# Optimization experiments

Measured on AMD Instinct MI355X. Metric: run time of the kernel, lower is better.

The kernel has to match this reference:

```python
import math
import jax
import jax.numpy as jnp
from jax import lax

D_MODEL = 2048
BATCH = 1
SEQ = 16384
DEPTH = 4

GRID_W = 64
CTX_LEN = 256
N_EVEN = (DEPTH + 1) // 2
N_ODD = DEPTH // 2

A_HEADS = 8
A_QK_DIM = 64
A_V_DIM = 2 * A_QK_DIM
A_QKV = A_HEADS * 2 * A_QK_DIM
B_HEADS = 8
B_HEAD_DIM = 128
B_QKV = B_HEADS * B_HEAD_DIM
WIN_R = 8
WIN_C = 16
S5_CH = 512
S5_GROUP = 16
S5_GROUPS = S5_CH // S5_GROUP
S5_STATE = 64
RET_HEADS = 12
RET_HEAD_DIM = 128
RET_WIDTH = RET_HEADS * RET_HEAD_DIM
RET_CHUNK = 128
EVEN_IN = 3 * A_QKV + 3 * B_QKV
EVEN_OUT = A_HEADS * A_V_DIM + B_QKV
ODD_IN = S5_CH + 4 * RET_WIDTH
ODD_OUT = S5_CH + RET_WIDTH
D_FF = -(-8 * D_MODEL // (3 * 256)) * 256

Q_BLOCK = 128
ROPE_BASE = 10000.0
EPS = 1e-6
NEG_INF = -1e30
F32 = jnp.float32


def rms_norm(x, w=None):
    xf = x.astype(F32)
    y = xf * lax.rsqrt(jnp.mean(xf * xf, axis=-1, keepdims=True) + EPS)
    if w is not None:
        y = y * w.astype(F32)
    return y.astype(x.dtype)


def modulate(h, shift, scale):
    return h * (1.0 + scale) + shift


def split_cols(t, sizes):
    outs, start = [], 0
    for s in sizes:
        outs.append(t[..., start:start + s])
        start += s
    return outs


def swiglu(h, w13, w2):
    a, b = jnp.split(h @ w13, 2, axis=-1)
    return (jax.nn.silu(a) * b) @ w2


def axial_rope_tables(n_tokens, dim):
    n_freq = dim // 4
    freq = ROPE_BASE ** (-jnp.arange(n_freq, dtype=F32) / n_freq)
    t = jnp.arange(n_tokens)
    row = (t // GRID_W).astype(F32)
    col = (t % GRID_W).astype(F32)
    ang = jnp.stack([row[:, None] * freq, col[:, None] * freq], axis=1)
    ang = jnp.broadcast_to(ang[:, :, None, :], (n_tokens, 2, 2, n_freq)).reshape(n_tokens, dim)
    return jnp.cos(ang), jnp.sin(ang)


def apply_axial_rope(x, cos, sin):
    shp = x.shape
    xr = x.reshape(shp[:-1] + (2, 2, shp[-1] // 4))
    rot = jnp.stack([-xr[..., 1, :], xr[..., 0, :]], axis=-2).reshape(shp)
    return (x * cos + rot * sin).astype(x.dtype)


def diff_attention(q1, q2, k1, k2, v, lam):
    b, h, nq, dqk = q1.shape
    nb = nq // Q_BLOCK
    scale = dqk ** -0.5

    def to_blocks(q):
        return jnp.moveaxis(q.reshape(b, h, nb, Q_BLOCK, dqk), 2, 0)

    def one_block(qs):
        qa, qb = qs
        s1 = jnp.einsum('bhqd,bhkd->bhqk', qa, k1).astype(F32) * scale
        s2 = jnp.einsum('bhqd,bhkd->bhqk', qb, k2).astype(F32) * scale
        p = jax.nn.softmax(s1, axis=-1) - lam * jax.nn.softmax(s2, axis=-1)
        return jnp.einsum('bhqk,bhkd->bhqd', p.astype(v.dtype), v)

    o = lax.map(one_block, (to_blocks(q1), to_blocks(q2)))
    return jnp.moveaxis(o, 0, 2).reshape(b, h, nq, v.shape[-1])


def softmax_attention(q, k, v):
    s = jnp.einsum('bhqd,bhkd->bhqk', q, k).astype(F32) * (q.shape[-1] ** -0.5)
    return jnp.einsum('bhqk,bhkd->bhqd', jax.nn.softmax(s, axis=-1).astype(v.dtype), v)


def neighborhood_attention(q, k, v, k_ctx, v_ctx, rpb):
    bsz, nh, n, dh = q.shape
    rows = n // GRID_W
    wr = min(WIN_R, rows)
    scale = dh ** -0.5
    qg = q.reshape(bsz, nh, rows, GRID_W, dh)
    kg = k.reshape(bsz, nh, rows, GRID_W, dh)
    vg = v.reshape(bsz, nh, rows, GRID_W, dh)
    r = jnp.arange(rows)
    r0 = jnp.clip(r - wr // 2, 0, rows - wr)
    ridx = r0[:, None] + jnp.arange(wr)[None, :]
    kw = kg[:, :, ridx].reshape(bsz, nh, rows, wr * GRID_W, dh)
    vw = vg[:, :, ridx].reshape(bsz, nh, rows, wr * GRID_W, dh)
    j = jnp.arange(GRID_W)
    c0 = jnp.clip(j - WIN_C // 2, 0, GRID_W - WIN_C)
    col_ok = (j[None, :] >= c0[:, None]) & (j[None, :] < c0[:, None] + WIN_C)
    col_ok = jnp.broadcast_to(col_ok[:, None, :], (GRID_W, wr, GRID_W)).reshape(GRID_W, wr * GRID_W)
    drow = ridx - r[:, None] + (WIN_R - 1)
    dcol = jnp.clip(j[None, :] - j[:, None] + (WIN_C - 1), 0, 2 * WIN_C - 2)
    bias = rpb.astype(F32)[:, drow][:, :, :, dcol]
    bias = bias.transpose(0, 1, 3, 2, 4).reshape(nh, rows, GRID_W, wr * GRID_W)
    s_loc = jnp.einsum('bhrqd,bhrkd->bhrqk', qg, kw).astype(F32) * scale + bias
    s_loc = jnp.where(col_ok, s_loc, NEG_INF)
    s_ctx = jnp.einsum('bhrqd,bhkd->bhrqk', qg, k_ctx).astype(F32) * scale
    p = jax.nn.softmax(jnp.concatenate([s_loc, s_ctx], axis=-1), axis=-1).astype(v.dtype)
    n_loc = wr * GRID_W
    o = (jnp.einsum('bhrqk,bhrkd->bhrqd', p[..., :n_loc], vw)
         + jnp.einsum('bhrqk,bhkd->bhrqd', p[..., n_loc:], v_ctx))
    return o.reshape(bsz, nh, n, dh)


def even_mixer(h, hc, w_in, w_out, lq1, lk1, lq2, lk2, subln_w, rpb, lambda_init,
               rope_cos, rope_sin, compute_ctx):
    sizes = [A_QKV] * 3 + [B_QKV] * 3
    qa, ka, va, qb, kb, vb = split_cols(h @ w_in, sizes)
    qac, kac, vac, qbc, kbc, vbc = split_cols(hc @ w_in, sizes)

    def a_qk(t):
        return t.reshape(t.shape[0], t.shape[1], A_HEADS, 2, A_QK_DIM).transpose(0, 2, 3, 1, 4)

    def heads(t, nh):
        return t.reshape(t.shape[0], t.shape[1], nh, -1).transpose(0, 2, 1, 3)

    def merge(o):
        return o.transpose(0, 2, 1, 3).reshape(o.shape[0], o.shape[2], -1)

    def a_out(o):
        return merge(rms_norm(o, subln_w) * (1.0 - lambda_init))

    lam = (jnp.exp(jnp.sum(lq1.astype(F32) * lk1.astype(F32)))
           - jnp.exp(jnp.sum(lq2.astype(F32) * lk2.astype(F32))) + lambda_init)
    q_a = apply_axial_rope(a_qk(qa), rope_cos, rope_sin)
    k_a = apply_axial_rope(a_qk(ka), rope_cos, rope_sin)
    q_ac, k_ac, v_ac = a_qk(qac), a_qk(kac), heads(vac, A_HEADS)
    k1 = jnp.concatenate([k_ac[:, :, 0], k_a[:, :, 0]], axis=2)
    k2 = jnp.concatenate([k_ac[:, :, 1], k_a[:, :, 1]], axis=2)
    v_all = jnp.concatenate([v_ac, heads(va, A_HEADS)], axis=2)
    o_a = a_out(diff_attention(q_a[:, :, 0], q_a[:, :, 1], k1, k2, v_all, lam))
    k_bc, v_bc = heads(kbc, B_HEADS), heads(vbc, B_HEADS)
    o_b = merge(neighborhood_attention(heads(qb, B_HEADS), heads(kb, B_HEADS), heads(vb, B_HEADS),
                                       k_bc, v_bc, rpb))
    y = jnp.concatenate([o_a, o_b], axis=-1).astype(h.dtype) @ w_out
    if not compute_ctx:
        return y, None
    o_ac = a_out(diff_attention(q_ac[:, :, 0], q_ac[:, :, 1], k_ac[:, :, 0], k_ac[:, :, 1], v_ac, lam))
    o_bc = merge(softmax_attention(heads(qbc, B_HEADS), k_bc, v_bc))
    yc = jnp.concatenate([o_ac, o_bc], axis=-1).astype(hc.dtype) @ w_out
    return y, yc


def s5_discretize(lam_re, lam_im, b_re, b_im, log_step):
    lr, li = lam_re.astype(F32), lam_im.astype(F32)
    dt = jnp.exp(log_step.astype(F32))[:, None]
    mag = jnp.exp(lr * dt)
    ar, ai = mag * jnp.cos(li * dt), mag * jnp.sin(li * dt)
    den = lr * lr + li * li
    nr, ni = ar - 1.0, ai
    fr = (nr * lr + ni * li) / den
    fi = (ni * lr - nr * li) / den
    br_, bi_ = b_re.astype(F32), b_im.astype(F32)
    bbr = fr[..., None] * br_ - fi[..., None] * bi_
    bbi = fr[..., None] * bi_ + fi[..., None] * br_
    return ar, ai, bbr, bbi


def _linear_recurrence_op(e1, e2):
    a1r, a1i, b1r, b1i = e1
    a2r, a2i, b2r, b2i = e2
    return (a1r * a2r - a1i * a2i, a1r * a2i + a1i * a2r,
            a2r * b1r - a2i * b1i + b2r, a2r * b1i + a2i * b1r + b2i)


def s5_scan(u, ar, ai, bbr, bbi, h0, reverse):
    xr = jnp.einsum('bngc,gpc->bngp', u, bbr)
    xi = jnp.einsum('bngc,gpc->bngp', u, bbi)
    if h0 is not None:
        h0r, h0i = h0
        pos = -1 if reverse else 0
        xr = xr.at[:, pos].add(ar * h0r - ai * h0i)
        xi = xi.at[:, pos].add(ar * h0i + ai * h0r)
    a_r = jnp.broadcast_to(ar, xr.shape)
    a_i = jnp.broadcast_to(ai, xr.shape)
    _, _, hr, hi = lax.associative_scan(_linear_recurrence_op, (a_r, a_i, xr, xi), axis=1, reverse=reverse)
    return hr, hi


def s5_readout(hr, hi, c_re, c_im):
    return jnp.einsum('bngp,gcp->bngc', hr, c_re) - jnp.einsum('bngp,gcp->bngc', hi, c_im)


def s5_glu(y, w_glu):
    y = jax.nn.gelu(y.reshape(y.shape[0], y.shape[1], S5_CH))
    return y * jax.nn.sigmoid(y @ w_glu.astype(F32))


def s5_mixer(u, uc, lam_re, lam_im, b_re, b_im, c_re, c_im, log_step, d_skip, w_glu, compute_ctx):
    def groups(t):
        return t.astype(F32).reshape(t.shape[0], t.shape[1], S5_GROUPS, S5_GROUP)

    ug, ucg = groups(u), groups(uc)
    d = d_skip.astype(F32).reshape(S5_GROUPS, S5_GROUP)
    y = ug * d
    yc = ucg * d if compute_ctx else None
    for direction, reverse in ((0, False), (1, True)):
        ar, ai, bbr, bbi = s5_discretize(lam_re[direction], lam_im[direction], b_re[direction],
                                         b_im[direction], log_step[direction])
        cr, ci = c_re[direction].astype(F32), c_im[direction].astype(F32)
        hcr, hci = s5_scan(ucg, ar, ai, bbr, bbi, None, reverse)
        end = 0 if reverse else -1
        hr, hi = s5_scan(ug, ar, ai, bbr, bbi, (hcr[:, end], hci[:, end]), reverse)
        y = y + s5_readout(hr, hi, cr, ci)
        if compute_ctx:
            yc = yc + s5_readout(hcr, hci, cr, ci)
    out = s5_glu(y, w_glu).astype(u.dtype)
    if not compute_ctx:
        return out, None
    return out, s5_glu(yc, w_glu).astype(uc.dtype)


def retention_chunkwise(q, k, v, log_g, s0):
    b, h, n, d = q.shape
    nc = n // RET_CHUNK
    idx = jnp.arange(RET_CHUNK, dtype=F32)
    diff = idx[:, None] - idx[None, :]
    intra = jnp.where(diff >= 0, jnp.exp(log_g[:, None, None] * jnp.maximum(diff, 0.0)), 0.0)
    q_dec = jnp.exp(log_g[:, None] * (idx + 1.0))[:, :, None]
    k_dec = jnp.exp(log_g[:, None] * (RET_CHUNK - 1.0 - idx))[:, :, None]
    c_dec = jnp.exp(log_g * RET_CHUNK)[:, None, None]

    def chunks(t):
        return jnp.moveaxis(t.reshape(b, h, nc, RET_CHUNK, t.shape[-1]), 2, 0)
# ... rest of the reference not shown
```

## Files before the change

kernel.hip:

```cpp
#include <hip/hip_runtime.h>
#include <cstdio>
#include <cstdint>

#define LAS __attribute__((address_space(3)))
#define GAS __attribute__((address_space(1)))
typedef unsigned short bf16_t;
typedef short bf16x8 __attribute__((ext_vector_type(8)));
typedef short s16x4 __attribute__((ext_vector_type(4)));
typedef float f32x2 __attribute__((ext_vector_type(2)));
typedef float f32x4 __attribute__((ext_vector_type(4)));
typedef float f32x16 __attribute__((ext_vector_type(16)));
typedef unsigned u32x2 __attribute__((ext_vector_type(2)));
typedef unsigned u32x4 __attribute__((ext_vector_type(4)));

typedef _Float16 h16;
typedef _Float16 h16x8 __attribute__((ext_vector_type(8)));
typedef _Float16 h16x4 __attribute__((ext_vector_type(4)));
typedef float f32x8 __attribute__((ext_vector_type(8)));
__device__ __forceinline__ void ld8h(const h16* p, f32x4& a, f32x4& b) { const h16x8 h = *(const h16x8*)p; const f32x8 f = __builtin_convertvector(h, f32x8); a = (f32x4){f[0], f[1], f[2], f[3]}; b = (f32x4){f[4], f[5], f[6], f[7]}; }
__device__ __forceinline__ void st8h(h16* p, const f32x4 a, const f32x4 b) { const f32x8 f = {a.x, a.y, a.z, a.w, b.x, b.y, b.z, b.w}; *(h16x8*)p = __builtin_convertvector(f, h16x8); }
constexpr int DM = 2048, SEQ = 16384, NCTX = 256, NT = SEQ + NCTX;
constexpr int DFF = 5632, LDP = 6144;
constexpr int NIN_E = 6144, NIN_O = 6656;
constexpr float LOG2E = 1.4426950408889634f;
// ... 420 lines not shown
#define PVK(L, H) (bf16x8){L[0], L[1], L[2], L[3], H[0], H[1], H[2], H[3]}
__device__ __forceinline__ void v_mma4(f32x16& od, const VFrag& f, bf16x8 pa0, bf16x8 pa1, bf16x8 pa2, bf16x8 pa3) {
  od = __builtin_amdgcn_mfma_f32_32x32x16_bf16(pa0, PVK(f.l0, f.h0), od, 0, 0, 0);
  od = __builtin_amdgcn_mfma_f32_32x32x16_bf16(pa1, PVK(f.l1, f.h1), od, 0, 0, 0);
  od = __builtin_amdgcn_mfma_f32_32x32x16_bf16(pa2, PVK(f.l2, f.h2), od, 0, 0, 0);
  od = __builtin_amdgcn_mfma_f32_32x32x16_bf16(pa3, PVK(f.l3, f.h3), od, 0, 0, 0);
}
__device__ __forceinline__ void pv_d0(f32x16* o, int vb, bf16x8 pa0, bf16x8 pa1, bf16x8 pa2, bf16x8 pa3) {
  VFrag fa, fb;
  v_load8<0>(fa, vb); v_load8<1>(fb, vb);
  asm volatile("s_waitcnt lgkmcnt(8)" ::: "memory"); SBAR();
  v_mma4(o[0], fa, pa0, pa1, pa2, pa3); SBAR();
  v_load8<2>(fa, vb);
  asm volatile("s_waitcnt lgkmcnt(8)" ::: "memory"); SBAR();
  v_mma4(o[1], fb, pa0, pa1, pa2, pa3); SBAR();
  v_load8<3>(fb, vb);
  asm volatile("s_waitcnt lgkmcnt(8)" ::: "memory"); SBAR();
  v_mma4(o[2], fa, pa0, pa1, pa2, pa3);
  asm volatile("s_waitcnt lgkmcnt(0)" ::: "memory"); SBAR();
  v_mma4(o[3], fb, pa0, pa1, pa2, pa3);
}

#define EX4(B_) do { px[(B_)] = __builtin_amdgcn_exp2f(px[(B_)]); px[(B_) + 1] = __builtin_amdgcn_exp2f(px[(B_) + 1]); px[(B_) + 2] = __builtin_amdgcn_exp2f(px[(B_) + 2]); px[(B_) + 3] = __builtin_amdgcn_exp2f(px[(B_) + 3]); } while (0)
__device__ __forceinline__ void pv_d0e(f32x16* o, int vb, bf16x8 pa0, bf16x8 pa1, bf16x8 pa2, bf16x8 pa3, f32x16& px) {
  VFrag fa, fb;
  v_load8<0>(fa, vb); v_load8<1>(fb, vb);
  asm volatile("s_waitcnt lgkmcnt(8)" ::: "memory"); SBAR();
  v_mma4(o[0], fa, pa0, pa1, pa2, pa3); EX4(0); SBAR();
  v_load8<2>(fa, vb);
  asm volatile("s_waitcnt lgkmcnt(8)" ::: "memory"); SBAR();
  v_mma4(o[1], fb, pa0, pa1, pa2, pa3); EX4(4); SBAR();
  v_load8<3>(fb, vb);
  asm volatile("s_waitcnt lgkmcnt(8)" ::: "memory"); SBAR();
  v_mma4(o[2], fa, pa0, pa1, pa2, pa3); EX4(8);
  asm volatile("s_waitcnt lgkmcnt(0)" ::: "memory"); SBAR();
  v_mma4(o[3], fb, pa0, pa1, pa2, pa3); EX4(12);
}
#undef EX4
typedef __bf16 bf16x2_t __attribute__((ext_vector_type(2)));
__device__ __forceinline__ float dot2sq(unsigned w, float c) { const bf16x2_t v = __builtin_bit_cast(bf16x2_t, w); return __builtin_amdgcn_fdot2_f32_bf16(v, v, c, false); }
__device__ __forceinline__ void expA(f32x16& p0) {
#pragma unroll
  for (int r = 0; r < 16; ++r) p0[r] = __builtin_amdgcn_exp2f(p0[r]);
}
__device__ __forceinline__ unsigned cvtpk_b(float lo, float hi) { const f32x2 v = {lo, hi}; const bf16x2_t b = __builtin_convertvector(v, bf16x2_t); return __builtin_bit_cast(unsigned, b); }
__device__ __forceinline__ void finishB(f32x16& p0, f32x16& p1, float& l_reg, bf16x8& pa0, bf16x8& pa1, bf16x8& pa2, bf16x8& pa3) {
#pragma unroll
  for (int r = 0; r < 16; ++r) p1[r] = __builtin_amdgcn_exp2f(p1[r]);
  float ps = 0;
#pragma unroll
  for (int r = 0; r < 16; ++r) ps += p0[r];
#pragma unroll
  for (int r = 0; r < 16; ++r) ps += p1[r];
  { auto rr = __builtin_amdgcn_permlane32_swap(__float_as_uint(ps), __float_as_uint(ps), false, false);
    ps = __uint_as_float(rr[0]) + __uint_as_float(rr[1]); }
  l_reg += ps;
#define PK4(P, BASE, OUT) do { unsigned a0 = cvtpk_b(P[BASE + 0], P[BASE + 1]), a1 = cvtpk_b(P[BASE + 2], P[BASE + 3]);   \
    unsigned b0 = cvtpk_b(P[BASE + 4], P[BASE + 5]), b1 = cvtpk_b(P[BASE + 6], P[BASE + 7]);                              \
    auto r0 = __builtin_amdgcn_permlane32_swap(a0, b0, false, false); auto r1 = __builtin_amdgcn_permlane32_swap(a1, b1, false, false); \
    u32x4 w = {r0[0], r1[0], r0[1], r1[1]}; OUT = *reinterpret_cast<bf16x8*>(&w); } while (0)
  PK4(p0, 0, pa0); PK4(p0, 8, pa1); PK4(p1, 0, pa2); PK4(p1, 8, pa3);
#undef PK4
}
__device__ __forceinline__ void k_pre(bf16x8 (&kf)[8], const char* Ks, int r32, int hi) {
#pragma unroll
  for (int d0 = 0; d0 < 4; ++d0) { const int cb = (d0 * 16 + hi * 8) * 2;
    kf[2 * d0] = *reinterpret_cast<const bf16x8*>(Ks + KSWZ64(r32, cb)); kf[2 * d0 + 1] = *reinterpret_cast<const bf16x8*>(Ks + KSWZ64(32 + r32, cb)); }
}
__device__ __forceinline__ void qkt_k(f32x16& p0, f32x16& p1, const f32x16& pinit, const bf16x8 (&kf)[8], const bf16x8* qr) {
  p0 = pinit; p1 = pinit;
#pragma unroll
// ... 7 lines not shown
    bf16x8 b1 = *reinterpret_cast<const bf16x8*>(Ks + KSWZ64(32 + r32, cb));
    p0 = __builtin_amdgcn_mfma_f32_32x32x16_bf16(b0, qr[d0], p0, 0, 0, 0);
    p1 = __builtin_amdgcn_mfma_f32_32x32x16_bf16(b1, qr[d0], p1, 0, 0, 0); }
}
__device__ __forceinline__ void attn_comp(const bf16_t* __restrict__ Qb, const bf16_t* __restrict__ Kh, const bf16_t* __restrict__ Vh, int seq, float kmx, char* lds, f32x16 (&o)[4], const int wv) {
  const int tid = wv * 64 + lane_now();
  const int wid = tid >> 6, lane = tid & 63, r32 = lane & 31, hi = lane >> 5;
  char* V_lds = lds + OFF_V; char* K_lds = lds + OFF_K;
  float* wsb = (float*)(lds + OFF_WS); float* li_l = wsb + wid * 64;
  float l_reg = 0; bf16x8 qr[4];
#pragma unroll
  for (int d = 0; d < 4; ++d) o[d] = f32x16{};
  const bf16_t* Qw = Qb + (long)(wid * QBLK + r32) * LDP + hi * 8;
#pragma unroll
  for (int d0 = 0; d0 < 4; ++d0) qr[d0] = *reinterpret_cast<const bf16x8*>(Qw + d0 * 16);
  float qsq = 0.f;
#pragma unroll
  for (int d0 = 0; d0 < 4; ++d0) { const u32x4 w = *reinterpret_cast<const u32x4*>(&qr[d0]); qsq = dot2sq(w.x, qsq); qsq = dot2sq(w.y, qsq); qsq = dot2sq(w.z, qsq); qsq = dot2sq(w.w, qsq); }
  { auto rr = __builtin_amdgcn_permlane32_swap(__float_as_uint(qsq), __float_as_uint(qsq), false, false); qsq = __uint_as_float(rr[0]) + __uint_as_float(rr[1]); }
  const int sr = tid >> 4, sc = (tid & 15) * 8, vst0 = v_st(sr, sc), vst1 = v_st(32 + sr, sc);
  const int kr = tid >> 3, kc = (tid & 7) * 8, kst = KSWZ64(kr, kc * 2);
  const int vb0 = (int)(uintptr_t)V_lds + v_rd_base(lane);
  struct { bf16x8 vs0, vs1, ks0; } sr_[1];
#define SLOAD(i, k0) do { sr_[i].vs0 = *reinterpret_cast<const bf16x8*>(&Vh[(long)((k0) + sr) * LDP + sc]); sr_[i].vs1 = *reinterpret_cast<const bf16x8*>(&Vh[(long)((k0) + 32 + sr) * LDP + sc]); \
    sr_[i].ks0 = *reinterpret_cast<const bf16x8*>(&Kh[(long)((k0) + kr) * LDP + kc]); } while (0)
#define SWRITE(b, i) do { *(bf16x8*)(V_lds + (b) * SHM_V + vst0) = sr_[i].vs0; *(bf16x8*)(V_lds + (b) * SHM_V + vst1) = sr_[i].vs1; \
    *(bf16x8*)(K_lds + (b) * SHM_K + kst) = sr_[i].ks0; } while (0)
#define SWAIT() asm volatile("s_waitcnt vmcnt(0)" ::: "memory")
  f32x16 pA0, pA1, pB0, pB1; bf16x8 pa0, pa1, pa2, pa3; const int NTL = seq / KVBLK;
  SLOAD(0, 0); asm volatile("s_waitcnt vmcnt(0)" ::: "memory"); SWRITE(0, 0); __syncthreads();
  const float mrow = sqrtf(qsq * kmx) * 1.01f;
  f32x16 pinit;
#pragma unroll
  for (int r = 0; r < 16; ++r) pinit[r] = -mrow;
  SLOAD(0, KVBLK);
  qkt_i(pA0, pA1, pinit, K_lds, qr, r32, hi); expA(pA0);
  SWAIT(); SWRITE(1, 0); __syncthreads();
  for (int j = 1; j + 1 < NTL; j += 2) {
    SLOAD(0, (j + 1) * KVBLK);
    { bf16x8 kf[8]; SBAR(); k_pre(kf, K_lds + SHM_K, r32, hi); SBAR(); qkt_k(pB0, pB1, pinit, kf, qr);
    finishB(pA0, pA1, l_reg, pa0, pa1, pa2, pa3); SBAR(); }
    pv_d0e(o, vb0, pa0, pa1, pa2, pa3, pB0);
    __syncthreads(); SWAIT(); SWRITE(0, 0);
    __syncthreads();
    SLOAD(0, (j + 2) * KVBLK);
    { bf16x8 kf[8]; SBAR(); k_pre(kf, K_lds, r32, hi); SBAR(); qkt_k(pA0, pA1, pinit, kf, qr);
    finishB(pB0, pB1, l_reg, pa0, pa1, pa2, pa3); SBAR(); }
    pv_d0e(o, vb0 + SHM_V, pa0, pa1, pa2, pa3, pA0);
    __syncthreads(); SWAIT(); SWRITE(1, 0);
    __syncthreads();
  }
  SBAR(); qkt_i(pB0, pB1, pinit, K_lds + SHM_K, qr, r32, hi);
  finishB(pA0, pA1, l_reg, pa0, pa1, pa2, pa3); SBAR();
  pv_d0e(o, vb0, pa0, pa1, pa2, pa3, pB0);
  __syncthreads();
  finishB(pB0, pB1, l_reg, pa0, pa1, pa2, pa3); SBAR();
  pv_d0(o, vb0 + SHM_V, pa0, pa1, pa2, pa3);
  if (hi == 0) li_l[r32] = l_reg; asm volatile("s_waitcnt lgkmcnt(0)" ::: "memory");
#pragma unroll
  for (int r = 0; r < 16; ++r) { const float rl = __builtin_amdgcn_rcpf(li_l[crow(r, hi)]);
#pragma unroll
    for (int d0 = 0; d0 < 4; ++d0) o[d0][r] *= rl; }
  __syncthreads();
#undef SLOAD
#undef SWRITE
#undef SWAIT
}

__device__ __forceinline__ void diff_unit(const bf16_t* __restrict__ PROJ, int h, int row0, int seq, float kmx0, float kmx1, float lam, float omli, const float* __restrict__ subln,
                                          float* __restrict__ O1, bf16_t* __restrict__ MIX, char* lds, const int wv) {
  const int tid = wv * 64 + lane_now();
  const int wid = tid >> 6, lane = tid & 63, r32 = lane & 31, hi = lane >> 5;
  f32x16 o[4];
  attn_comp(PROJ + (size_t)row0 * LDP + h * 128, PROJ + 1024 + h * 128, PROJ + 2048 + h * 128, seq, kmx0, lds, o, wv);
  float* O1w = O1 + (size_t)(row0 + wid * QBLK) * 1024 + h * 128 + r32;
#pragma unroll
  for (int r = 0; r < 16; ++r) { const int orow = crow(r, hi);
#pragma unroll
    for (int d0 = 0; d0 < 4; ++d0) O1w[(size_t)orow * 1024 + d0 * 32] = o[d0][r]; }
  attn_comp(PROJ + (size_t)row0 * LDP + h * 128 + 64, PROJ + 1024 + h * 128 + 64, PROJ + 2048 + h * 128, seq, kmx1, lds, o, wv);
  float sw[4];
#pragma unroll
  for (int d0 = 0; d0 < 4; ++d0) sw[d0] = subln[d0 * 32 + r32] * omli;
  bf16_t* Mw = MIX + (size_t)(row0 + wid * QBLK) * DM + h * 128 + r32;
#pragma unroll
  for (int r = 0; r < 16; ++r) { const int orow = crow(r, hi);
    float v[4]; float ss = 0.f;
#pragma unroll
// ... 192 lines not shown
  const bool lat = qb >= 0;
  const int row0 = lat ? NCTX + 256 * qb : 0;
  float* wsl = (float*)(lds + 32768) + wid * 64; float* al_l = wsl; float* li_l = wsl + 32;
  float* rpbL = (float*)(lds + 32768 + 2048);
  if (lat && tid < 480) { const int dr = tid >> 5, dc = tid & 31; rpbL[tid] = dc < 31 ? rpb_h[dr * 31 + dc] * LOG2E : 0.f; }
  bf16x8 qr[8];
  { const bf16_t* Qw = PROJ + (size_t)(row0 + wid * 32 + r32) * LDP + 3072 + h * 128 + hi * 8;
#pragma unroll
    for (int d0 = 0; d0 < 8; ++d0) qr[d0] = *reinterpret_cast<const bf16x8*>(Qw + d0 * 16); }
  const int qrow = 4 * qb + (wid >> 1), jq = 32 * (wid & 1) + r32;
  const int r0q = min(max(qrow - 4, 0), 248), c0 = min(max(jq - 8, 0), 48), R0 = min(max(4 * qb - 4, 0), 244);
  const int ntile = lat ? 16 : 4, nloc = lat ? 12 : 0;
  f32x16 o[4];
#pragma unroll
  for (int d = 0; d < 4; ++d) o[d] = f32x16{};
  float m_reg = -1e30f, l_reg = 0.f;
  const int vb0 = (int)(uintptr_t)lds + v_rd_base(lane);
  const int sr = tid >> 4, sc8 = (tid & 15) * 8;
  bf16x8 k0, k1, v0, v1;
#define NA_LOAD(tile_) do { const bool lc_ = (tile_) < nloc; const int krow0_ = lc_ ? NCTX + 64 * (R0 + (tile_)) : 64 * ((tile_) - nloc); \
    const bf16_t* Kg_ = PROJ + (size_t)krow0_ * LDP + 4096 + h * 128; const bf16_t* Vg_ = PROJ + (size_t)krow0_ * LDP + 5120 + h * 128; \
    k0 = *reinterpret_cast<const bf16x8*>(Kg_ + (size_t)sr * LDP + sc8); k1 = *reinterpret_cast<const bf16x8*>(Kg_ + (size_t)(32 + sr) * LDP + sc8); \
    v0 = *reinterpret_cast<const bf16x8*>(Vg_ + (size_t)sr * LDP + sc8); v1 = *reinterpret_cast<const bf16x8*>(Vg_ + (size_t)(32 + sr) * LDP + sc8); } while (0)
  NA_LOAD(0);
#pragma unroll 1
  for (int tile = 0; tile < ntile; ++tile) {
    const bool local = tile < nloc; const int kr = R0 + tile;
    *(bf16x8*)(lds + KSWZ128(sr, sc8 * 2)) = k0; *(bf16x8*)(lds + KSWZ128(32 + sr, sc8 * 2)) = k1;
    *(bf16x8*)(lds + 16384 + v_st(sr, sc8)) = v0; *(bf16x8*)(lds + 16384 + v_st(32 + sr, sc8)) = v1;
    if (tile + 1 < ntile) NA_LOAD(tile + 1);
    __syncthreads();
    const bool active = !local || (kr >= r0q && kr < r0q + 8);
    if (active) {
      f32x16 p0, p1;
      qkt128(p0, p1, lds, qr, r32, hi);
      if (local) {
        const float* bl = rpbL + (kr - qrow + 7) * 32 + 15 - jq;
#pragma unroll
        for (int r = 0; r < 16; ++r) { const int j0 = crow(r, hi), j1 = j0 + 32;
          const bool ok0 = (j0 >= c0) && (j0 < c0 + 16), ok1 = (j1 >= c0) && (j1 < c0 + 16);
          const float b0 = bl[ok0 ? j0 : jq], b1 = bl[ok1 ? j1 : jq];
          p0[r] = ok0 ? p0[r] + b0 : -1e30f; p1[r] = ok1 ? p1[r] + b1 : -1e30f; }
      }
      float pmax = p0[0];
#pragma unroll
      for (int r = 1; r < 16; ++r) pmax = fmaxf(pmax, p0[r]);
#pragma unroll
      for (int r = 0; r < 16; ++r) pmax = fmaxf(pmax, p1[r]);
      { auto rr = __builtin_amdgcn_permlane32_swap(__float_as_uint(pmax), __float_as_uint(pmax), false, false); pmax = fmaxf(__uint_as_float(rr[0]), __uint_as_float(rr[1])); }
      const float mn = fmaxf(m_reg, pmax); const float alpha = __builtin_amdgcn_exp2f(m_reg - mn); m_reg = mn;
      float ps = 0.f;
#pragma unroll
      for (int r = 0; r < 16; ++r) { p0[r] = __builtin_amdgcn_exp2f(p0[r] - mn); p1[r] = __builtin_amdgcn_exp2f(p1[r] - mn); ps += p0[r] + p1[r]; }
      { auto rr = __builtin_amdgcn_permlane32_swap(__float_as_uint(ps), __float_as_uint(ps), false, false); ps = __uint_as_float(rr[0]) + __uint_as_float(rr[1]); }
      l_reg = l_reg * alpha + ps;
      if (hi == 0) al_l[r32] = alpha; asm volatile("s_waitcnt lgkmcnt(0)" ::: "memory");
#pragma unroll
      for (int r = 0; r < 16; ++r) { const float a = al_l[crow(r, hi)];
#pragma unroll
        for (int d = 0; d < 4; ++d) o[d][r] *= a; }
      bf16x8 pa0, pa1, pa2, pa3;
      p_to_frag(p0, p1, pa0, pa1, pa2, pa3);
      pv_d0(o, vb0 + 16384, pa0, pa1, pa2, pa3);
    }
    __syncthreads();
  }
#undef NA_LOAD
  if (hi == 0) li_l[r32] = l_reg; asm volatile("s_waitcnt lgkmcnt(0)" ::: "memory");
  bf16_t* Mw = MIX + (size_t)(row0 + wid * 32) * DM + 1024 + h * 128 + r32;
#pragma unroll
  for (int r = 0; r < 16; ++r) { const int orow = crow(r, hi); const float rl = __builtin_amdgcn_rcpf(li_l[orow]);
#pragma unroll
    for (int d0 = 0; d0 < 4; ++d0) { const unsigned pk = cvtpk(o[d0][r] * rl, 0.f); Mw[(size_t)orow * DM + d0 * 32] = (bf16_t)(pk & 0xffffu); } }
  __syncthreads();
}
}

#define XB_TMO      128
#define XB_XCNT(j)  (256  + 64 * (j))
#define XB_XSUB(j)  (1280 + 64 * (j))
#define XB_XGEN(j)  (2304 + 64 * (j))
#define XB_TOP      3328
#define XB_TOPGEN   3392
#define XCD_BAR_WORDS 3456
#define XB_SPIN_CAP (1u << 22)
__device__ __forceinline__ unsigned xb_ld(unsigned* p)              { return __hip_atomic_load(p, __ATOMIC_RELAXED, __HIP_MEMORY_SCOPE_AGENT); }
__device__ __forceinline__ unsigned xb_add(unsigned* p, unsigned v) { return __hip_atomic_fetch_add(p, v, __ATOMIC_RELAXED, __HIP_MEMORY_SCOPE_AGENT); }
__device__ __forceinline__ unsigned xb_xcc_id() { return (unsigned)__builtin_amdgcn_s_getreg((3 << 11) | 20) & 0xFu; }
#define XB_SPIN(cond, bar) do { unsigned _sp = 0; while (cond) { __builtin_amdgcn_s_sleep(1); \
// ... 50 lines not shown
    LAS unsigned char* lds; char* ldsg;
    int wave, vcu, G, gw, NGW;
};

template <int MODE>
__device__ __forceinline__ void transpose_item(const float* __restrict__ W, int K, int N, bf16_t* __restrict__ WT, LAS float* scr, int item, int lane) {
    const int nblk = N / 32, kb = item / nblk, nb = item % nblk, k0 = 64 * kb, n0 = 32 * nb;
#pragma unroll 8
    for (int i = 0; i < 32; ++i) { const int kk = 2 * i + (lane >> 5); scr[kk * 33 + (lane & 31)] = W[(size_t)(k0 + kk) * N + n0 + (lane & 31)]; }
    LDS_WAIT(); asm volatile("" ::: "memory");
    int d0;
    if (MODE == 1) { const int half = n0 >= DFF ? 1 : 0, j0 = n0 - half * DFF; d0 = (j0 >> 7) * 256 + half * 128 + (j0 & 127); } else d0 = n0;
    const int c = lane & 7;
#pragma unroll
    for (int j = 0; j < 4; ++j) { const int n = (lane >> 3) + 8 * j; const LAS float* s = scr + (8 * c) * 33 + n;
        u32x4 o; o.x = cvt_pk_bf16(s[0 * 33], s[1 * 33]); o.y = cvt_pk_bf16(s[2 * 33], s[3 * 33]); o.z = cvt_pk_bf16(s[4 * 33], s[5 * 33]); o.w = cvt_pk_bf16(s[6 * 33], s[7 * 33]);
        *(u32x4*)(WT + (size_t)(d0 + n) * K + k0 + 8 * c) = o; }
    LDS_WAIT(); asm volatile("" ::: "memory");
}

struct Args { const float* in[31]; float* out; unsigned char* ws; int ph_lo, ph_hi, li, pad; };
enum { I_X = 0, I_C, I_CTX, I_CCTX, I_ADAW, I_ADAB, I_N1W, I_N2W, I_W13, I_W2, I_EWIN, I_EWOUT, I_LQ1, I_LK1, I_LQ2, I_LK2, I_SUBLN, I_RPB,
       I_OWIN, I_OWOUT, I_LAMRE, I_LAMIM, I_BRE, I_BIM, I_CRE, I_CIM, I_LOGSTEP, I_S5D, I_WGLU, I_DECAY, I_FNW };
constexpr int PH_PER_LAYER = 10, P_FINAL = 1 + 4 * PH_PER_LAYER, NPHASE = P_FINAL + 1;

typedef __attribute__((address_space(4))) const unsigned char* kaptr_t;
__device__ __forceinline__ const float* ldin(int i) {
    kaptr_t ka = (kaptr_t)__builtin_amdgcn_kernarg_segment_ptr();
    unsigned off = (unsigned)i * 8u; asm volatile("" : "+s"(off));
    const unsigned long long pv = *(const unsigned long long __attribute__((address_space(4)))*)(ka + off);
    return (const float*)(const GAS float*)pv;
}
__global__ void __launch_bounds__(512, 2) fwd(Args args) {
    extern __shared__ __attribute__((aligned(16))) unsigned char lds_raw[];
    Frame F;
    F.lds = (LAS unsigned char*)lds_raw; F.ldsg = (char*)lds_raw;
    F.wave = __builtin_amdgcn_readfirstlane((int)threadIdx.x >> 6);
    F.G = gridDim.x; { const int bx = blockIdx.x; F.vcu = (F.G % 8 == 0) ? (bx % 8) * (F.G / 8) + bx / 8 : bx; }
    F.gw = F.vcu * 8 + F.wave; F.NGW = F.G * 8;
    unsigned char* ws = (unsigned char*)ldin(32);
    unsigned* ctl = (unsigned*)(ws + WS_CTL);
    for (int u = threadIdx.x; u < (LDS_BYTES - LDSCTL_OFF) / 4; u += 512) ((LAS unsigned*)(F.lds + LDSCTL_OFF))[u] = 0u;
    __syncthreads();
    const int lo = args.ph_lo, hi = args.ph_hi;
    volatile LAS unsigned* MISC = (volatile LAS unsigned*)(F.lds + MISC_OFF);
    XcdBarrier bar; bar.bar = ctl + CW_BAR + args.li * BAR_STRIDE; bar.x = 0; bar.st = nullptr;
// ... 73 lines not shown
                        const float bbr = fr * br - fi * bi, bbi = fr * bi + fi * br;
                        const float cr = cre[p], ci = cim[p];
                        const float zr = cr * bbr - ci * bbi, zi = cr * bbi + ci * bbr;
                        float wr_ = 1.f, wi_ = 0.f;
#pragma unroll
                        for (int q = 0; q < 16; ++q) { Kt[q] += zr * wr_ - zi * wi_; const float t2 = wr_ * ar - wi_ * ai; wi_ = wr_ * ai + wi_ * ar; wr_ = t2; }
                    }
                    k0[(dir * 16 + cp) * 16 + c] = Kt[0];
                    __syncthreads();
                    bf16_t* W2 = W2Tb + (size_t)((jl2 * 32 + g) * 256) * 512;
                    if (dir == 0) {
#pragma unroll
                        for (int q = 1; q < 16; ++q) { const bf16_t kv = (bf16_t)(cvt_pk_bf16(Kt[q], 0.f) & 0xffffu);
                            for (int sq = 0; sq + q < 16; ++sq) W2[(size_t)((sq + q) * 16 + cp) * 512 + sq * 16 + c] = kv; }
                        const float dd = (c == cp) ? ldin(I_S5D)[jl2 * 512 + g * 16 + c] : 0.f;
                        const bf16_t kd = (bf16_t)(cvt_pk_bf16(Kt[0] + k0[(16 + cp) * 16 + c] + dd, 0.f) & 0xffffu);
                        for (int t = 0; t < 16; ++t) W2[(size_t)(t * 16 + cp) * 512 + t * 16 + c] = kd;
                    } else {
#pragma unroll
                        for (int q = 1; q < 16; ++q) { const bf16_t kv = (bf16_t)(cvt_pk_bf16(Kt[q], 0.f) & 0xffffu);
                            for (int t = 0; t + q < 16; ++t) W2[(size_t)(t * 16 + cp) * 512 + (t + q) * 16 + c] = kv; }
                    }
                }
                if (ptid < 128) {
                    const int dir = ptid >> 6, p = ptid & 63;
                    const int pg = (jl2 * 2 + dir) * 32 + g;
                    const float dt = expf(ldin(I_LOGSTEP)[pg]);
                    const float lr = ldin(I_LAMRE)[pg * 64 + p], li = ldin(I_LAMIM)[pg * 64 + p];
                    const float mag = expf(lr * dt); float sn, cs; sincosf(li * dt, &sn, &cs);
                    const float ar = mag * cs, ai = mag * sn, den = lr * lr + li * li, nr = ar - 1.f, ni = ai;
                    const float fr = (nr * lr + ni * li) / den, fi = (ni * lr - nr * li) / den;
                    float pr[17], pi[17]; pr[0] = 1.f; pi[0] = 0.f;
#pragma unroll
                    for (int q = 1; q < 17; ++q) { pr[q] = pr[q - 1] * ar - pi[q - 1] * ai; pi[q] = pr[q - 1] * ai + pi[q - 1] * ar; }
                    bf16_t* W1r = W1Tb + (size_t)((jl2 * 32 + g) * 256 + dir * 128 + 2 * p) * 256;
                    const float* bre = ldin(I_BRE) + (size_t)(pg * 64 + p) * 16; const float* bim = ldin(I_BIM) + (size_t)(pg * 64 + p) * 16;
#pragma unroll
                    for (int c = 0; c < 16; ++c) { const float br = bre[c], bi = bim[c]; const float bbr = fr * br - fi * bi, bbi = fr * bi + fi * br;
#pragma unroll
                        for (int t = 0; t < 16; ++t) { const float per = dir ? pr[t] : pr[15 - t], pei = dir ? pi[t] : pi[15 - t]; const float vr = per * bbr - pei * bbi, vi = per * bbi + pei * bbr;
                            W1r[t * 16 + c] = (bf16_t)(cvt_pk_bf16(vr, 0.f) & 0xffffu); W1r[256 + t * 16 + c] = (bf16_t)(cvt_pk_bf16(vi, 0.f) & 0xffffu); } }
                    bf16_t* W2 = W2Tb + (size_t)((jl2 * 32 + g) * 256) * 512 + 256 + dir * 128 + 2 * p;
                    const float* cre = ldin(I_CRE) + (size_t)(pg * 16) * 64 + p; const float* cim = ldin(I_CIM) + (size_t)(pg * 16) * 64 + p;
#pragma unroll
                    for (int cp = 0; cp < 16; ++cp) { const float cr = cre[cp * 64], ci = cim[cp * 64];
#pragma unroll
                        for (int t = 0; t < 16; ++t) { const float per = dir ? pr[16 - t] : pr[t + 1], pei = dir ? pi[16 - t] : pi[t + 1]; const float zr = cr * per - ci * pei, zi = cr * pei + ci * per;
                            *(unsigned*)(W2 + (size_t)(t * 16 + cp) * 512) = cvt_pk_bf16(zr, -zi); } }
                }
                __syncthreads();
            }
        }
        {
            LAS float* scr = (LAS float*)(F.lds + pwave * 16384);
            constexpr int IT_IN_E = 32 * (NIN_E / 32), IT_IN_O = 32 * (NIN_O / 32), IT_OUT = 32 * 64, IT_13 = 32 * (2 * DFF / 32), IT_2 = (DFF / 64) * 64;
            constexpr int IT_LAYER_E = IT_IN_E + IT_OUT + IT_13 + IT_2, IT_LAYER_O = IT_IN_O + IT_OUT + IT_13 + IT_2;
            constexpr int IT_TR = 2 * IT_LAYER_E + 2 * IT_LAYER_O;
            constexpr int IT_ROPE = 64, IT_XW = NCTX, IT_LAM = 1, IT_WG = 2 * 128;
            constexpr int IT_ALL = IT_TR + IT_ROPE + IT_XW + IT_LAM + IT_WG;
            for (int it = pgw; it < IT_ALL; it += pNGW) {
                int r = it;
                if (r < IT_TR) {
                    const int pair = r / (IT_LAYER_E + IT_LAYER_O); r -= pair * (IT_LAYER_E + IT_LAYER_O);
                    int L, odd; if (r < IT_LAYER_E) { L = 2 * pair; odd = 0; } else { L = 2 * pair + 1; odd = 1; r -= IT_LAYER_E; }
                    const int itin = odd ? IT_IN_O : IT_IN_E, nin = odd ? NIN_O : NIN_E;
                    if (r < itin) { const float* W = odd ? ldin(I_OWIN) + (size_t)pair * DM * NIN_O : ldin(I_EWIN) + (size_t)pair * DM * NIN_E;
                        transpose_item<0>(W, DM, nin, (bf16_t*)(ws + WS_WIN + (size_t)L * 26 * MiB), scr, r, plane); continue; } r -= itin;
                    if (r < IT_OUT) { const float* W = (odd ? ldin(I_OWOUT) : ldin(I_EWOUT)) + (size_t)pair * DM * DM;
                        transpose_item<0>(W, DM, DM, (bf16_t*)(ws + WS_WOUT + (size_t)L * 8 * MiB), scr, r, plane); continue; } r -= IT_OUT;
                    if (r < IT_13) { transpose_item<1>(ldin(I_W13) + (size_t)L * DM * 2 * DFF, DM, 2 * DFF, (bf16_t*)(ws + WS_W13 + (size_t)L * 44 * MiB), scr, r, plane); continue; } r -= IT_13;
                    transpose_item<0>(ldin(I_W2) + (size_t)L * DFF * DM, DFF, DM, (bf16_t*)(ws + WS_W2 + (size_t)L * 22 * MiB), scr, r, plane); continue;
                }
                r -= IT_TR;
                if (r < IT_ROPE) { const int idx = r * 64 + plane, pos = idx >> 4, f = idx & 15;
                    const float freq = powf(10000.f, -(float)f / 16.f); const float ang = (float)pos * freq; float sn, cs; sincosf(ang, &sn, &cs);
                    ROPE[idx * 2] = cs; ROPE[idx * 2 + 1] = sn; continue; }
                r -= IT_ROPE;
                if (r < IT_XW) { const float* src = ldin(I_CTX) + (size_t)r * DM;
#pragma unroll
                    for (int j = 0; j < 4; ++j) { const int c = 8 * (plane + 64 * j); st8h(XW + (size_t)r * DM + c, *(const f32x4*)(src + c), *(const f32x4*)(src + c + 4)); }
                    continue; }
                r -= IT_XW;
                if (r >= IT_LAM) { r -= IT_LAM; const int j2 = r >> 7; transpose_item<0>(ldin(I_WGLU) + (size_t)j2 * 512 * 512, 512, 512, WGTb + (size_t)j2 * 512 * 512, scr, r & 127, plane); continue; }
// ... 139 lines not shown
                for (int b = 0; b < 5; ++b) {
                    f32x2 e[26];
#pragma unroll
                    for (int q = 0; q < 26; ++q) { const int s_ = s0 + b * 26 + q; e[q] = *(const f32x2*)(Eg + (size_t)S5ROW(s_) * 256); }
#pragma unroll
                    for (int q = 0; q < 26; ++q) { const float nhr = ar * hr - ai * hi2 + e[q].x, nhi = ar * hi2 + ai * hr + e[q].y; hr = nhr; hi2 = nhi;
                        const float t2 = pwr * ar - pwi * ai; pwi = pwr * ai + pwi * ar; pwr = t2; }
                }
                segT[pwave * 64 + p] = (f32x2){hr, hi2};
                __syncthreads();
                hr = 0.f; hi2 = 0.f;
                for (int v = 0; v < pwave; ++v) { const f32x2 T = segT[v * 64 + p]; const float nhr = pwr * hr - pwi * hi2 + T.x, nhi = pwr * hi2 + pwi * hr + T.y; hr = nhr; hi2 = nhi; }
                for (int b = 0; b < 5; ++b) {
                    f32x2 e[26];
#pragma unroll
                    for (int q = 0; q < 26; ++q) { const int s_ = s0 + b * 26 + q; e[q] = *(const f32x2*)(Eg + (size_t)S5ROW(s_) * 256); }
#pragma unroll
                    for (int q = 0; q < 26; ++q) { const int s_ = s0 + b * 26 + q; *(unsigned*)(Hg + (size_t)S5ROW(s_) * 512) = cvt_pk_bf16(hr, hi2);
                        const float nhr = ar * hr - ai * hi2 + e[q].x, nhi = ar * hi2 + ai * hr + e[q].y; hr = nhr; hi2 = nhi; }
                }
#undef S5ROW
                __syncthreads();
            }
            for (int idx = pvcu * 512 + ptid; idx < 2 * 12 * 4096; idx += pG * 512) {
                const int dir = idx / (12 * 4096), h = (idx >> 12) % 12, e = idx & 4095;
                const float lg2 = -log1pf(expf(-ldin(I_DECAY)[(jl * 2 + dir) * 12 + h])) * LOG2E;
                const float gC = __builtin_amdgcn_exp2f(lg2 * 256.f);
                const size_t base = (size_t)(dir * 12 + h) * rt::NCH * 16384 + (size_t)e * 4;
                const h16* kvp = KVb + base; bf16_t* sp = SINb + base;
                f32x4 S = {0.f, 0.f, 0.f, 0.f};
                const long stp = dir ? -16384 : 16384; const long o1 = dir ? 64 * 16384 : 16384;
#define R2OFF(i_) ((i_) == 0 ? 0L : o1 + (long)((i_) - 1) * stp)
                typedef _Float16 h16x4 __attribute__((ext_vector_type(4)));
                h16x4 kv[13];
#pragma unroll
                for (int q = 0; q < 13; ++q) kv[q] = *(const h16x4*)(kvp + R2OFF(q));
#pragma unroll
                for (int b = 0; b < 5; ++b) {
                    h16x4 nx[13];
                    if (b < 4) {
#pragma unroll
                        for (int q = 0; q < 13; ++q) nx[q] = *(const h16x4*)(kvp + R2OFF((b + 1) * 13 + q));
                    }
#pragma unroll
                    for (int q = 0; q < 13; ++q) { u32x2 pk; pk.x = cvt_pk_bf16(S.x, S.y); pk.y = cvt_pk_bf16(S.z, S.w); *(u32x2*)(sp + R2OFF(b * 13 + q)) = pk; S = S * gC + __builtin_convertvector(kv[q], f32x4); }
                    if (b < 4) {
#pragma unroll
// ... 152 lines not shown
```

Measured before the change: 10.72 ms.

## Split K/V staging, double-buffer neighborhood tiles, dynamic prologue scheduling, vectorize S5 weight build

Several independent changes. In the attention loop, K is now written to LDS before the PV step while V is written after it, and the exp2 of the second score half moves into the PV MFMA section, removing one barrier per iteration. The neighborhood-attention kernel gains double-buffered LDS tiles so the next tile's global loads overlap compute. The weight-transpose prologue switches from a static stride to a static-then-atomic-counter work queue, S5 weight construction is spread over all threads with packed vector stores, and the retention loop start is rotated to rebalance CUs. These add LDS usage, atomics and register pressure.

After: 10.45 ms, median of 2. -2.6%, faster.

```diff
diff --git a/kernel.hip b/kernel.hip
--- a/kernel.hip
+++ b/kernel.hip
@@ -466,20 +466,22 @@
 }
 
 #define EX4(B_) do { px[(B_)] = __builtin_amdgcn_exp2f(px[(B_)]); px[(B_) + 1] = __builtin_amdgcn_exp2f(px[(B_) + 1]); px[(B_) + 2] = __builtin_amdgcn_exp2f(px[(B_) + 2]); px[(B_) + 3] = __builtin_amdgcn_exp2f(px[(B_) + 3]); } while (0)
-__device__ __forceinline__ void pv_d0e(f32x16* o, int vb, bf16x8 pa0, bf16x8 pa1, bf16x8 pa2, bf16x8 pa3, f32x16& px) {
+#define EY4(B_) do { py[(B_)] = __builtin_amdgcn_exp2f(py[(B_)]); py[(B_) + 1] = __builtin_amdgcn_exp2f(py[(B_) + 1]); py[(B_) + 2] = __builtin_amdgcn_exp2f(py[(B_) + 2]); py[(B_) + 3] = __builtin_amdgcn_exp2f(py[(B_) + 3]); } while (0)
+__device__ __forceinline__ void pv_d0e(f32x16* o, int vb, bf16x8 pa0, bf16x8 pa1, bf16x8 pa2, bf16x8 pa3, f32x16& px, f32x16& py) {
   VFrag fa, fb;
   v_load8<0>(fa, vb); v_load8<1>(fb, vb);
   asm volatile("s_waitcnt lgkmcnt(8)" ::: "memory"); SBAR();
-  v_mma4(o[0], fa, pa0, pa1, pa2, pa3); EX4(0); SBAR();
+  v_mma4(o[0], fa, pa0, pa1, pa2, pa3); EX4(0); EY4(0); SBAR();
   v_load8<2>(fa, vb);
   asm volatile("s_waitcnt lgkmcnt(8)" ::: "memory"); SBAR();
-  v_mma4(o[1], fb, pa0, pa1, pa2, pa3); EX4(4); SBAR();
+  v_mma4(o[1], fb, pa0, pa1, pa2, pa3); EX4(4); EY4(4); SBAR();
   v_load8<3>(fb, vb);
   asm volatile("s_waitcnt lgkmcnt(8)" ::: "memory"); SBAR();
-  v_mma4(o[2], fa, pa0, pa1, pa2, pa3); EX4(8);
+  v_mma4(o[2], fa, pa0, pa1, pa2, pa3); EX4(8); EY4(8);
   asm volatile("s_waitcnt lgkmcnt(0)" ::: "memory"); SBAR();
-  v_mma4(o[3], fb, pa0, pa1, pa2, pa3); EX4(12);
-}
+  v_mma4(o[3], fb, pa0, pa1, pa2, pa3); EX4(12); EY4(12);
+}
+#undef EY4
 #undef EX4
 typedef __bf16 bf16x2_t __attribute__((ext_vector_type(2)));
 __device__ __forceinline__ float dot2sq(unsigned w, float c) { const bf16x2_t v = __builtin_bit_cast(bf16x2_t, w); return __builtin_amdgcn_fdot2_f32_bf16(v, v, c, false); }
@@ -489,8 +491,6 @@
 }
 __device__ __forceinline__ unsigned cvtpk_b(float lo, float hi) { const f32x2 v = {lo, hi}; const bf16x2_t b = __builtin_convertvector(v, bf16x2_t); return __builtin_bit_cast(unsigned, b); }
 __device__ __forceinline__ void finishB(f32x16& p0, f32x16& p1, float& l_reg, bf16x8& pa0, bf16x8& pa1, bf16x8& pa2, bf16x8& pa3) {
-#pragma unroll
-  for (int r = 0; r < 16; ++r) p1[r] = __builtin_amdgcn_exp2f(p1[r]);
   float ps = 0;
 #pragma unroll
   for (int r = 0; r < 16; ++r) ps += p0[r];
@@ -544,11 +544,13 @@
   const int kr = tid >> 3, kc = (tid & 7) * 8, kst = KSWZ64(kr, kc * 2);
   const int vb0 = (int)(uintptr_t)V_lds + v_rd_base(lane);
   struct { bf16x8 vs0, vs1, ks0; } sr_[1];
-#define SLOAD(i, k0) do { sr_[i].vs0 = *reinterpret_cast<const bf16x8*>(&Vh[(long)((k0) + sr) * LDP + sc]); sr_[i].vs1 = *reinterpret_cast<const bf16x8*>(&Vh[(long)((k0) + 32 + sr) * LDP + sc]); \
-    sr_[i].ks0 = *reinterpret_cast<const bf16x8*>(&Kh[(long)((k0) + kr) * LDP + kc]); } while (0)
-#define SWRITE(b, i) do { *(bf16x8*)(V_lds + (b) * SHM_V + vst0) = sr_[i].vs0; *(bf16x8*)(V_lds + (b) * SHM_V + vst1) = sr_[i].vs1; \
-    *(bf16x8*)(K_lds + (b) * SHM_K + kst) = sr_[i].ks0; } while (0)
+#define SLOAD(i, k0) do { sr_[i].ks0 = *reinterpret_cast<const bf16x8*>(&Kh[(long)((k0) + kr) * LDP + kc]); \
+    sr_[i].vs0 = *reinterpret_cast<const bf16x8*>(&Vh[(long)((k0) + sr) * LDP + sc]); sr_[i].vs1 = *reinterpret_cast<const bf16x8*>(&Vh[(long)((k0) + 32 + sr) * LDP + sc]); } while (0)
+#define SWRITEK(b, i) do { *(bf16x8*)(K_lds + (b) * SHM_K + kst) = sr_[i].ks0; } while (0)
+#define SWRITEV(b, i) do { *(bf16x8*)(V_lds + (b) * SHM_V + vst0) = sr_[i].vs0; *(bf16x8*)(V_lds + (b) * SHM_V + vst1) = sr_[i].vs1; } while (0)
+#define SWRITE(b, i) do { SWRITEK(b, i); SWRITEV(b, i); } while (0)
 #define SWAIT() asm volatile("s_waitcnt vmcnt(0)" ::: "memory")
+#define SWAITK() asm volatile("s_waitcnt vmcnt(2)" ::: "memory")
   f32x16 pA0, pA1, pB0, pB1; bf16x8 pa0, pa1, pa2, pa3; const int NTL = seq / KVBLK;
   SLOAD(0, 0); asm volatile("s_waitcnt vmcnt(0)" ::: "memory"); SWRITE(0, 0); __syncthreads();
   const float mrow = sqrtf(qsq * kmx) * 1.01f;
@@ -556,25 +558,25 @@
 #pragma unroll
   for (int r = 0; r < 16; ++r) pinit[r] = -mrow;
   SLOAD(0, KVBLK);
-  qkt_i(pA0, pA1, pinit, K_lds, qr, r32, hi); expA(pA0);
+  qkt_i(pA0, pA1, pinit, K_lds, qr, r32, hi); expA(pA0); expA(pA1);
   SWAIT(); SWRITE(1, 0); __syncthreads();
   for (int j = 1; j + 1 < NTL; j += 2) {
     SLOAD(0, (j + 1) * KVBLK);
     { bf16x8 kf[8]; SBAR(); k_pre(kf, K_lds + SHM_K, r32, hi); SBAR(); qkt_k(pB0, pB1, pinit, kf, qr);
     finishB(pA0, pA1, l_reg, pa0, pa1, pa2, pa3); SBAR(); }
-    pv_d0e(o, vb0, pa0, pa1, pa2, pa3, pB0);
-    __syncthreads(); SWAIT(); SWRITE(0, 0);
-    __syncthreads();
+    SWAITK(); SWRITEK(0, 0); SBAR();
+    pv_d0e(o, vb0, pa0, pa1, pa2, pa3, pB0, pB1);
+    __syncthreads(); SWAIT(); SWRITEV(0, 0);
     SLOAD(0, (j + 2) * KVBLK);
     { bf16x8 kf[8]; SBAR(); k_pre(kf, K_lds, r32, hi); SBAR(); qkt_k(pA0, pA1, pinit, kf, qr);
     finishB(pB0, pB1, l_reg, pa0, pa1, pa2, pa3); SBAR(); }
-    pv_d0e(o, vb0 + SHM_V, pa0, pa1, pa2, pa3, pA0);
-    __syncthreads(); SWAIT(); SWRITE(1, 0);
-    __syncthreads();
+    SWAITK(); SWRITEK(1, 0); SBAR();
+    pv_d0e(o, vb0 + SHM_V, pa0, pa1, pa2, pa3, pA0, pA1);
+    __syncthreads(); SWAIT(); SWRITEV(1, 0);
   }
   SBAR(); qkt_i(pB0, pB1, pinit, K_lds + SHM_K, qr, r32, hi);
   finishB(pA0, pA1, l_reg, pa0, pa1, pa2, pa3); SBAR();
-  pv_d0e(o, vb0, pa0, pa1, pa2, pa3, pB0);
+  pv_d0e(o, vb0, pa0, pa1, pa2, pa3, pB0, pB1);
   __syncthreads();
   finishB(pB0, pB1, l_reg, pa0, pa1, pa2, pa3); SBAR();
   pv_d0(o, vb0 + SHM_V, pa0, pa1, pa2, pa3);
@@ -586,6 +588,9 @@
   __syncthreads();
 #undef SLOAD
 #undef SWRITE
+#undef SWRITEK
+#undef SWRITEV
+#undef SWAITK
 #undef SWAIT
 }
 
@@ -824,18 +829,19 @@
     const bf16_t* Kg_ = PROJ + (size_t)krow0_ * LDP + 4096 + h * 128; const bf16_t* Vg_ = PROJ + (size_t)krow0_ * LDP + 5120 + h * 128; \
     k0 = *reinterpret_cast<const bf16x8*>(Kg_ + (size_t)sr * LDP + sc8); k1 = *reinterpret_cast<const bf16x8*>(Kg_ + (size_t)(32 + sr) * LDP + sc8); \
     v0 = *reinterpret_cast<const bf16x8*>(Vg_ + (size_t)sr * LDP + sc8); v1 = *reinterpret_cast<const bf16x8*>(Vg_ + (size_t)(32 + sr) * LDP + sc8); } while (0)
-  NA_LOAD(0);
+#define NA_WRITE(bo_) do { *(bf16x8*)(lds + (bo_) + KSWZ128(sr, sc8 * 2)) = k0; *(bf16x8*)(lds + (bo_) + KSWZ128(32 + sr, sc8 * 2)) = k1; \
+    *(bf16x8*)(lds + (bo_) + 16384 + v_st(sr, sc8)) = v0; *(bf16x8*)(lds + (bo_) + 16384 + v_st(32 + sr, sc8)) = v1; } while (0)
+  NA_LOAD(0); NA_WRITE(0); if (ntile > 1) NA_LOAD(1);
+  __syncthreads();
 #pragma unroll 1
   for (int tile = 0; tile < ntile; ++tile) {
     const bool local = tile < nloc; const int kr = R0 + tile;
-    *(bf16x8*)(lds + KSWZ128(sr, sc8 * 2)) = k0; *(bf16x8*)(lds + KSWZ128(32 + sr, sc8 * 2)) = k1;
-    *(bf16x8*)(lds + 16384 + v_st(sr, sc8)) = v0; *(bf16x8*)(lds + 16384 + v_st(32 + sr, sc8)) = v1;
-    if (tile + 1 < ntile) NA_LOAD(tile + 1);
-    __syncthreads();
+    const int bo = (tile & 1) * 65536;
+    if (tile + 1 < ntile) { NA_WRITE(65536 - bo); if (tile + 2 < ntile) NA_LOAD(tile + 2); }
     const bool active = !local || (kr >= r0q && kr < r0q + 8);
     if (active) {
       f32x16 p0, p1;
-      qkt128(p0, p1, lds, qr, r32, hi);
+      qkt128(p0, p1, lds + bo, qr, r32, hi);
       if (local) {
         const float* bl = rpbL + (kr - qrow + 7) * 32 + 15 - jq;
 #pragma unroll
@@ -863,10 +869,11 @@
         for (int d = 0; d < 4; ++d) o[d][r] *= a; }
       bf16x8 pa0, pa1, pa2, pa3;
       p_to_frag(p0, p1, pa0, pa1, pa2, pa3);
-      pv_d0(o, vb0 + 16384, pa0, pa1, pa2, pa3);
+      pv_d0(o, vb0 + bo + 16384, pa0, pa1, pa2, pa3);
     }
     __syncthreads();
   }
+#undef NA_WRITE
 #undef NA_LOAD
   if (hi == 0) li_l[r32] = l_reg; asm volatile("s_waitcnt lgkmcnt(0)" ::: "memory");
   bf16_t* Mw = MIX + (size_t)(row0 + wid * 32) * DM + 1024 + h * 128 + r32;
@@ -963,6 +970,9 @@
 struct Args { const float* in[31]; float* out; unsigned char* ws; int ph_lo, ph_hi, li, pad; };
 enum { I_X = 0, I_C, I_CTX, I_CCTX, I_ADAW, I_ADAB, I_N1W, I_N2W, I_W13, I_W2, I_EWIN, I_EWOUT, I_LQ1, I_LK1, I_LQ2, I_LK2, I_SUBLN, I_RPB,
        I_OWIN, I_OWOUT, I_LAMRE, I_LAMIM, I_BRE, I_BIM, I_CRE, I_CIM, I_LOGSTEP, I_S5D, I_WGLU, I_DECAY, I_FNW };
+#ifndef PRO_ROUNDS
+#define PRO_ROUNDS 25
+#endif
 constexpr int PH_PER_LAYER = 10, P_FINAL = 1 + 4 * PH_PER_LAYER, NPHASE = P_FINAL + 1;
 
 typedef __attribute__((address_space(4))) const unsigned char* kaptr_t;
@@ -1082,8 +1092,8 @@
                             for (int t = 0; t + q < 16; ++t) W2[(size_t)(t * 16 + cp) * 512 + (t + q) * 16 + c] = kv; }
                     }
                 }
-                if (ptid < 128) {
-                    const int dir = ptid >> 6, p = ptid & 63;
+                {
+                    const int tq = ptid >> 7, dir = (ptid >> 6) & 1, p = ptid & 63;
                     const int pg = (jl2 * 2 + dir) * 32 + g;
                     const float dt = expf(ldin(I_LOGSTEP)[pg]);
                     const float lr = ldin(I_LAMRE)[pg * 64 + p], li = ldin(I_LAMIM)[pg * 64 + p];
@@ -1095,18 +1105,37 @@
                     for (int q = 1; q < 17; ++q) { pr[q] = pr[q - 1] * ar - pi[q - 1] * ai; pi[q] = pr[q - 1] * ai + pi[q - 1] * ar; }
                     bf16_t* W1r = W1Tb + (size_t)((jl2 * 32 + g) * 256 + dir * 128 + 2 * p) * 256;
                     const float* bre = ldin(I_BRE) + (size_t)(pg * 64 + p) * 16; const float* bim = ldin(I_BIM) + (size_t)(pg * 64 + p) * 16;
-#pragma unroll
-                    for (int c = 0; c < 16; ++c) { const float br = bre[c], bi = bim[c]; const float bbr = fr * br - fi * bi, bbi = fr * bi + fi * br;
-#pragma unroll
-                        for (int t = 0; t < 16; ++t) { const float per = dir ? pr[t] : pr[15 - t], pei = dir ? pi[t] : pi[15 - t]; const float vr = per * bbr - pei * bbi, vi = per * bbi + pei * bbr;
-                            W1r[t * 16 + c] = (bf16_t)(cvt_pk_bf16(vr, 0.f) & 0xffffu); W1r[256 + t * 16 + c] = (bf16_t)(cvt_pk_bf16(vi, 0.f) & 0xffffu); } }
+                    float bbr[16], bbi[16];
+#pragma unroll
+                    for (int c = 0; c < 16; ++c) { const float br = bre[c], bi = bim[c]; bbr[c] = fr * br - fi * bi; bbi[c] = fr * bi + fi * br; }
+#pragma unroll 1
+                    for (int t4 = 0; t4 < 4; ++t4) {
+                        float per = 0.f, pei = 0.f;
+#pragma unroll
+                        for (int tt = 0; tt < 16; ++tt) { if (tt == 4 * tq + t4) { per = dir ? pr[tt] : pr[15 - tt]; pei = dir ? pi[tt] : pi[15 - tt]; } }
+                        const int t = 4 * tq + t4;
+#pragma unroll
+                        for (int c8 = 0; c8 < 2; ++c8) { u32x4 vre, vim;
+#define S5W1(c_, re_) ((re_) ? (per * bbr[c_] - pei * bbi[c_]) : (per * bbi[c_] + pei * bbr[c_]))
+                            vre.x = cvt_pk_bf16(S5W1(8 * c8 + 0, 1), S5W1(8 * c8 + 1, 1)); vre.y = cvt_pk_bf16(S5W1(8 * c8 + 2, 1), S5W1(8 * c8 + 3, 1));
+                            vre.z = cvt_pk_bf16(S5W1(8 * c8 + 4, 1), S5W1(8 * c8 + 5, 1)); vre.w = cvt_pk_bf16(S5W1(8 * c8 + 6, 1), S5W1(8 * c8 + 7, 1));
+                            vim.x = cvt_pk_bf16(S5W1(8 * c8 + 0, 0), S5W1(8 * c8 + 1, 0)); vim.y = cvt_pk_bf16(S5W1(8 * c8 + 2, 0), S5W1(8 * c8 + 3, 0));
+                            vim.z = cvt_pk_bf16(S5W1(8 * c8 + 4, 0), S5W1(8 * c8 + 5, 0)); vim.w = cvt_pk_bf16(S5W1(8 * c8 + 6, 0), S5W1(8 * c8 + 7, 0));
+#undef S5W1
+                            *(u32x4*)(W1r + t * 16 + 8 * c8) = vre; *(u32x4*)(W1r + 256 + t * 16 + 8 * c8) = vim; }
+                    }
                     bf16_t* W2 = W2Tb + (size_t)((jl2 * 32 + g) * 256) * 512 + 256 + dir * 128 + 2 * p;
                     const float* cre = ldin(I_CRE) + (size_t)(pg * 16) * 64 + p; const float* cim = ldin(I_CIM) + (size_t)(pg * 16) * 64 + p;
-#pragma unroll
-                    for (int cp = 0; cp < 16; ++cp) { const float cr = cre[cp * 64], ci = cim[cp * 64];
-#pragma unroll
-                        for (int t = 0; t < 16; ++t) { const float per = dir ? pr[16 - t] : pr[t + 1], pei = dir ? pi[16 - t] : pi[t + 1]; const float zr = cr * per - ci * pei, zi = cr * pei + ci * per;
-                            *(unsigned*)(W2 + (size_t)(t * 16 + cp) * 512) = cvt_pk_bf16(zr, -zi); } }
+#pragma unroll 1
+                    for (int t4 = 0; t4 < 4; ++t4) {
+                        float per = 0.f, pei = 0.f;
+#pragma unroll
+                        for (int tt = 0; tt < 16; ++tt) { if (tt == 4 * tq + t4) { per = dir ? pr[16 - tt] : pr[tt + 1]; pei = dir ? pi[16 - tt] : pi[tt + 1]; } }
+                        const int t = 4 * tq + t4;
+#pragma unroll
+                        for (int cp = 0; cp < 16; ++cp) { const float cr = cre[cp * 64], ci = cim[cp * 64]; const float zr = cr * per - ci * pei, zi = cr * pei + ci * per;
+                            *(unsigned*)(W2 + (size_t)(t * 16 + cp) * 512) = cvt_pk_bf16(zr, -zi); }
+                    }
                 }
                 __syncthreads();
             }
@@ -1118,7 +1147,18 @@
             constexpr int IT_TR = 2 * IT_LAYER_E + 2 * IT_LAYER_O;
             constexpr int IT_ROPE = 64, IT_XW = NCTX, IT_LAM = 1, IT_WG = 2 * 128;
             constexpr int IT_ALL = IT_TR + IT_ROPE + IT_XW + IT_LAM + IT_WG;
-            for (int it = pgw; it < IT_ALL; it += pNGW) {
+            const int nstat = min(IT_ALL, PRO_ROUNDS * pNGW);
+            const int nx = (pG % 8 == 0) ? 8 : 1, xq = (nx == 8) ? ((int)blockIdx.x & 7) : 0;
+            unsigned* qctr = ctl + CW_DQ + 64 + xq * 32;
+            int sit = pgw, d0 = 0, dleft = 0; unsigned jpend = 0u;
+            for (;;) {
+                int it;
+                if (sit < nstat) { it = sit; sit += pNGW; if (sit >= nstat && plane == 0) jpend = __hip_atomic_fetch_add(qctr, 1u, __ATOMIC_RELAXED, __HIP_MEMORY_SCOPE_AGENT); }
+                else {
+                    if (dleft == 0) { const unsigned jq = (unsigned)__builtin_amdgcn_readfirstlane((int)jpend); d0 = nstat + (int)(jq * (unsigned)nx + (unsigned)xq) * 2; if (d0 >= IT_ALL) break; dleft = 2;
+                        if (plane == 0) jpend = __hip_atomic_fetch_add(qctr, 1u, __ATOMIC_RELAXED, __HIP_MEMORY_SCOPE_AGENT); }
+                    it = d0 + (2 - dleft); --dleft; if (it >= IT_ALL) continue;
+                }
                 int r = it;
                 if (r < IT_TR) {
                     const int pair = r / (IT_LAYER_E + IT_LAYER_O); r -= pair * (IT_LAYER_E + IT_LAYER_O);
@@ -1304,7 +1344,7 @@
 #undef S5ROW
                 __syncthreads();
             }
-            for (int idx = pvcu * 512 + ptid; idx < 2 * 12 * 4096; idx += pG * 512) {
+            for (int idx = ((pvcu + pG - (64 % pG)) % pG) * 512 + ptid; idx < 2 * 12 * 4096; idx += pG * 512) {
                 const int dir = idx / (12 * 4096), h = (idx >> 12) % 12, e = idx & 4095;
                 const float lg2 = -log1pf(expf(-ldin(I_DECAY)[(jl * 2 + dir) * 12 + h])) * LOG2E;
                 const float gC = __builtin_amdgcn_exp2f(lg2 * 256.f);
```
